# Kernel tuning notes

Hardware: AMD Instinct MI355X
Metric: run time of the kernel (lower is better)

The kernel has to match this reference:

```python
"""One inference step (context pass + denoising step) of a 2-layer hybrid diffusion backbone.

Each layer is a single pre-RMSNorm, adaLN-modulated mixer sub-layer with four parallel head groups
(Hymba-style) that share ONE combined input projection and ONE output projection:
  A: FNet Fourier mixing (4 channel groups x 128, real part of 2-D DFT over (positions, group channels))
  B: PoolFormer multi-scale pooling (4 channel groups, centred windows 2/4/8/16, mean minus token)
  C: differential attention (4 heads, q1/q2/k1/k2 of dim 64, values of dim 128, learned lambda)
  D: Conformer convolution module (GLU -> depthwise conv width 31 -> LayerNorm -> swish -> pointwise)
Every branch is multiplied by its own SiLU gate path before the shared output projection.

Inputs:
  x_prompt  (BATCH, SEQ, D_MODEL)         context tokens of new requests (group i)
  x_sample  (DEC_BATCH, DEC_SEQ, D_MODEL) noisy latent tokens, flattened GRID_W-wide grid (group ii)
  cache_k   (DEC_BATCH, DEPTH, 4, PAST_LEN, 128) cached context keys [k1 | k2] per layer / head
  cache_v   (DEC_BATCH, DEPTH, 4, PAST_LEN, 128) cached context values per layer / head
  c         (DEC_BATCH, D_MODEL) conditioning vector of denoising requests
  c_ctx     (D_MODEL,) learned constant conditioning of context tokens
  weights   stacked over DEPTH (see setup_inputs)
Outputs (tuple):
  y_prompt     (BATCH, SEQ, D_MODEL)
  y_sample     (DEC_BATCH, DEC_SEQ, D_MODEL)
  new_cache_k  (BATCH, DEPTH, 4, SEQ, 128)
  new_cache_v  (BATCH, DEPTH, 4, SEQ, 128)
"""
import math
import jax, jax.numpy as jnp
from jax import lax

D_MODEL = 2048
BATCH = 32
SEQ = 256
DEPTH = 2
DEC_BATCH = 8
DEC_SEQ = 1024
PAST_LEN = 256

GRID_W = 64
D_MIX = D_MODEL
N_MIXERS = 4
D_BRANCH = D_MIX // N_MIXERS
N_FFT_GROUPS = 4
FFT_GROUP = D_BRANCH // N_FFT_GROUPS
POOL_WINDOWS = (2, 4, 8, 16)
POOL_GROUP = D_BRANCH // len(POOL_WINDOWS)
N_ATT_HEADS = 4
DIFF_HEAD = D_BRANCH // (2 * N_ATT_HEADS)
QK_DIM = 2 * DIFF_HEAD
V_DIM = 2 * DIFF_HEAD
N_FREQ = DIFF_HEAD // 4
CONV_WIDTH = 31
ROPE_BASE = 10000.0
EPS = 1e-6
Q_BLOCK = 128
N_IN_CHUNKS = 11
D_IN_PROJ = N_IN_CHUNKS * D_BRANCH


def rmsnorm(x, g):
    xf = x.astype(jnp.float32)
    y = xf * lax.rsqrt(jnp.mean(xf * xf, axis=-1, keepdims=True) + EPS)
    return (y * g.astype(jnp.float32)).astype(x.dtype)


def layernorm(x, g, b):
    xf = x.astype(jnp.float32)
    mu = jnp.mean(xf, axis=-1, keepdims=True)
    var = jnp.mean(jnp.square(xf - mu), axis=-1, keepdims=True)
    y = (xf - mu) * lax.rsqrt(var + EPS)
    return (y * g.astype(jnp.float32) + b.astype(jnp.float32)).astype(x.dtype)


def axial_rope_tables(rows):
    t_row = jnp.repeat(jnp.arange(rows), GRID_W).astype(jnp.float32)
    t_col = jnp.tile(jnp.arange(GRID_W), rows).astype(jnp.float32)
    inv = ROPE_BASE ** (-jnp.arange(N_FREQ, dtype=jnp.float32) / N_FREQ)
    ang = jnp.stack([t_row[:, None] * inv, t_col[:, None] * inv], axis=1)
    return jnp.cos(ang), jnp.sin(ang)


def apply_rope(x, cos, sin):
    xs = x.astype(jnp.float32).reshape(x.shape[:-1] + (2, 2, N_FREQ))
    x1, x2 = xs[..., 0, :], xs[..., 1, :]
    cs, sn = cos[:, None], sin[:, None]
    y = jnp.stack([x1 * cs - x2 * sn, x2 * cs + x1 * sn], axis=-2)
    return y.reshape(x.shape).astype(x.dtype)


def fourier_mix(u, w_f):
    b, s, _ = u.shape
    uf = u.astype(jnp.float32).reshape(b, s, N_FFT_GROUPS, FFT_GROUP)
    mixed = jnp.fft.fft2(uf, axes=(1, 3), norm='ortho').real
    return mixed.reshape(b, s, D_BRANCH).astype(u.dtype) @ w_f


def pool_mix(u, w_pool, pool_scale):
    b, s, _ = u.shape
    uf = u.astype(jnp.float32)
    cs = jnp.pad(jnp.cumsum(uf, axis=1), ((0, 0), (1, 0), (0, 0)))
    t = jnp.arange(s)
    outs = []
    for gi, w in enumerate(POOL_WINDOWS):
        lo = jnp.clip(t - w // 2, 0, s)
        hi = jnp.clip(t - w // 2 + w, 0, s)
        sl = slice(gi * POOL_GROUP, (gi + 1) * POOL_GROUP)
        csg = cs[..., sl]
        mean = (csg[:, hi] - csg[:, lo]) / (hi - lo).astype(jnp.float32)[:, None]
        outs.append(mean - uf[..., sl])
    pooled = jnp.stack(outs, axis=2).astype(u.dtype)
    mixed = jnp.einsum('bsgc,gcd->bsgd', pooled, w_pool)
    return mixed.reshape(b, s, D_BRANCH) * pool_scale


def conv_module(a, g_glu, dw, dw_b, ln_g, ln_b, w_pw):
    u = a * jax.nn.sigmoid(g_glu)
    pad = CONV_WIDTH // 2
    y = lax.conv_general_dilated(u, dw[:, None, :].astype(u.dtype), window_strides=(1,),
                                 padding=[(pad, pad)], dimension_numbers=('NWC', 'WIO', 'NWC'),
                                 feature_group_count=D_BRANCH) + dw_b
    y = jax.nn.silu(layernorm(y, ln_g, ln_b))
    return y @ w_pw


def diff_attention(q, k, v, lam):
    b, h, sq = q.shape[:3]
    nblk = sq // Q_BLOCK
    qb = jnp.moveaxis(q.reshape(b, h, nblk, Q_BLOCK, 2, DIFF_HEAD), 2, 0)

    def block(qi):
        s = jnp.einsum('bhqmd,bhkmd->bhmqk', qi, k,
                       preferred_element_type=jnp.float32) * (DIFF_HEAD ** -0.5)
        p = jax.nn.softmax(s, axis=-1)
        att = p[:, :, 0] - lam * p[:, :, 1]
        return jnp.einsum('bhqk,bhkv->bhqv', att.astype(v.dtype), v)

    ob = lax.map(block, qb)
    return jnp.moveaxis(ob, 0, 2).reshape(b, h, sq, V_DIM)


def trunk_layer(x, cvec, l, p, rope=None, ctx_k=None, ctx_v=None):
    b, s, _ = x.shape
    shift, scale, gate = jnp.split(jax.nn.silu(cvec) @ p['w_mod'][l] + p['b_mod'][l], 3, axis=-1)
    h = rmsnorm(x, p['norm_g'][l]) * (1 + scale) + shift
    (f_x, f_g, p_x, p_g, q, k, v, a_g, c_a, c_b, c_g) = jnp.split(h @ p['w_in'][l], N_IN_CHUNKS, axis=-1)
    y_f = fourier_mix(f_x, p['w_fourier'][l]) * jax.nn.silu(f_g)
    y_p = pool_mix(p_x, p['w_pool'][l], p['pool_scale'][l]) * jax.nn.silu(p_g)
    y_c = conv_module(c_a, c_b, p['conv_dw'][l], p['conv_dw_b'][l], p['conv_ln_g'][l],
                      p['conv_ln_b'][l], p['w_conv_pw'][l]) * jax.nn.silu(c_g)
    q = q.reshape(b, s, N_ATT_HEADS, 2, DIFF_HEAD).transpose(0, 2, 1, 3, 4)
    k = k.reshape(b, s, N_ATT_HEADS, 2, DIFF_HEAD).transpose(0, 2, 1, 3, 4)
    v = v.reshape(b, s, N_ATT_HEADS, V_DIM).transpose(0, 2, 1, 3)
    lam_init = 0.8 - 0.6 * math.exp(-0.3 * l)
    lq1, lk1, lq2, lk2 = p['diff_lambda'][l].astype(jnp.float32)
    lam = jnp.exp(jnp.sum(lq1 * lk1)) - jnp.exp(jnp.sum(lq2 * lk2)) + lam_init
    if rope is None:
        o = diff_attention(q, k, v, lam)
    else:
        cos, sin = rope
        k_all = jnp.concatenate([ctx_k, apply_rope(k, cos, sin)], axis=2)
        v_all = jnp.concatenate([ctx_v, v], axis=2)
        o = diff_attention(apply_rope(q, cos, sin), k_all, v_all, lam)
    o = rmsnorm(o, p['subln_g'][l]) * (1 - lam_init)
    y_a = o.transpose(0, 2, 1, 3).reshape(b, s, D_BRANCH) * jax.nn.silu(a_g)
    y = jnp.concatenate([y_f, y_p, y_a, y_c], axis=-1) @ p['w_out'][l]
    return x + gate * y, k, v


def setup_inputs(seed: int = 0) -> dict:
    key = jax.random.key(seed)
    ks = jax.random.split(key, 24)
    f32 = jnp.float32

    def nrm(k, shape, scale=1.0):
        return jax.random.normal(k, shape, f32) * scale

    return {
        'x_prompt': nrm(ks[0], (BATCH, SEQ, D_MODEL)),
        'x_sample': nrm(ks[1], (DEC_BATCH, DEC_SEQ, D_MODEL)),
        'cache_k': nrm(ks[2], (DEC_BATCH, DEPTH, N_ATT_HEADS, PAST_LEN, QK_DIM)),
        'cache_v': nrm(ks[3], (DEC_BATCH, DEPTH, N_ATT_HEADS, PAST_LEN, V_DIM)),
        'c': nrm(ks[4], (DEC_BATCH, D_MODEL)),
        'c_ctx': nrm(ks[5], (D_MODEL,)),
        'norm_g': 1.0 + nrm(ks[6], (DEPTH, D_MODEL), 0.02),
        'w_mod': nrm(ks[7], (DEPTH, D_MODEL, 3 * D_MODEL), 0.3 * D_MODEL ** -0.5),
        'b_mod': nrm(ks[8], (DEPTH, 3 * D_MODEL), 0.02),
        'w_in': nrm(ks[9], (DEPTH, D_MODEL, D_IN_PROJ), D_MODEL ** -0.5),
        'w_fourier': nrm(ks[10], (DEPTH, D_BRANCH, D_BRANCH), D_BRANCH ** -0.5),
        'w_pool': nrm(ks[11], (DEPTH, len(POOL_WINDOWS), POOL_GROUP, POOL_GROUP), POOL_GROUP ** -0.5),
        'pool_scale': 1.0 + nrm(ks[12], (DEPTH, D_BRANCH), 0.02),
        'diff_lambda': nrm(ks[13], (DEPTH, 4, DIFF_HEAD), 0.1),
        'subln_g': 1.0 + nrm(ks[14], (DEPTH, V_DIM), 0.02),
        'conv_dw': nrm(ks[15], (DEPTH, CONV_WIDTH, D_BRANCH), CONV_WIDTH ** -0.5),
        'conv_dw_b': nrm(ks[16], (DEPTH, D_BRANCH), 0.02),
        'conv_ln_g': 1.0 + nrm(ks[17], (DEPTH, D_BRANCH), 0.02),
        'conv_ln_b': nrm(ks[18], (DEPTH, D_BRANCH), 0.02),
        'w_conv_pw': nrm(ks[19], (DEPTH, D_BRANCH, D_BRANCH), D_BRANCH ** -0.5),
        'w_out': nrm(ks[20], (DEPTH, D_MIX, D_MODEL), D_MIX ** -0.5),
        'final_g': 1.0 + nrm(ks[21], (D_MODEL,), 0.02),
    }


def reference(x_prompt, x_sample, cache_k, cache_v, c, c_ctx, norm_g, w_mod, b_mod, w_in,
              w_fourier, w_pool, pool_scale, diff_lambda, subln_g, conv_dw, conv_dw_b,
              conv_ln_g, conv_ln_b, w_conv_pw, w_out, final_g):
    p = {'norm_g': norm_g, 'w_mod': w_mod, 'b_mod': b_mod, 'w_in': w_in, 'w_fourier': w_fourier,
         'w_pool': w_pool, 'pool_scale': pool_scale, 'diff_lambda': diff_lambda,
         'subln_g': subln_g, 'conv_dw': conv_dw, 'conv_dw_b': conv_dw_b, 'conv_ln_g': conv_ln_g,
         'conv_ln_b': conv_ln_b, 'w_conv_pw': w_conv_pw, 'w_out': w_out}

    x = x_prompt
    ctx_keys, ctx_vals = [], []
    for l in range(DEPTH):
        x, k, v = trunk_layer(x, c_ctx, l, p)
        ctx_keys.append(k.reshape(k.shape[:3] + (QK_DIM,)))
        ctx_vals.append(v)
    y_prompt = rmsnorm(x, final_g)
    new_cache_k = jnp.stack(ctx_keys, axis=1)
    new_cache_v = jnp.stack(ctx_vals, axis=1)

    rows = x_sample.shape[1] // GRID_W
    rope = axial_rope_tables(rows)
    x = x_sample
    for l in range(DEPTH):
        ck = cache_k[:, l]
        ctx_k = ck.reshape(ck.shape[:3] + (2, DIFF_HEAD))
        x, _, _ = trunk_layer(x, c[:, None, :], l, p, rope, ctx_k, cache_v[:, l])
    y_sample = rmsnorm(x, final_g)
    return (y_prompt, y_sample, new_cache_k, new_cache_v)
```

## Files before the change

kernel.hip:

```cpp
#include <hip/hip_runtime.h>
#include <hip/hip_cooperative_groups.h>
#include <stdint.h>
#include <cstdio>
namespace cg = cooperative_groups;

typedef unsigned short bf16_t;
typedef short bf16x8 __attribute__((ext_vector_type(8)));
typedef short s16x4 __attribute__((ext_vector_type(4)));
typedef float f32x4 __attribute__((ext_vector_type(4)));
typedef float f32x2 __attribute__((ext_vector_type(2)));
typedef unsigned u32x4 __attribute__((ext_vector_type(4)));
typedef unsigned u32x2 __attribute__((ext_vector_type(2)));
#define DI __device__ __forceinline__
#define LDSP __attribute__((address_space(3))) void*
#define MFMA16(a, b, c) __builtin_amdgcn_mfma_f32_16x16x32_bf16((a), (b), (c), 0, 0, 0)

constexpr int DM = 2048, NTOK = 16384, NCTX = 8192;
constexpr int LDP = 5120;
constexpr int PC_FX = 0, PC_FG = 512, PC_PX = 1024, PC_PG = 1536, PC_Q = 2048, PC_K = 2560, PC_AG = 3072, PC_CA = 3584, PC_CB = 4096, PC_CG = 4608;
constexpr float EPS = 1e-6f;
constexpr int LDD = 2112;
constexpr int LDZ = 2112;
constexpr int LDC = 576;

// ... 469 lines not shown
#pragma unroll
          for (int j = 0; j < 4; ++j) ncv[(size_t)(s + j) * 128 + dv] = acc[mi][ni][j];
        }
      }
  } else {
    const int chunk = pn >> 1;
    if (dec && (chunk == 4 || chunk == 5)) {
      gemm_main<true, false>(A, 32, (size_t)NTOK * 32, B, 32, (size_t)5632 * 32, DM, acc);
      const f32x4* rope = (const f32x4*)(p.ws + OFF_ROPE);
#pragma unroll
      for (int mi = 0; mi < 8; ++mi) {
        const int s = (m0 - NCTX + wr * 128 + mi * 16 + fr) & 1023;
        const int prow = s >> 6, pcol = s & 63;
#pragma unroll
        for (int ax = 0; ax < 2; ++ax) {
          const int pos = ax ? pcol : prow;
          const f32x4 t0 = rope[pos * 8 + fq * 2], t1 = rope[pos * 8 + fq * 2 + 1];
          const float cs[4] = {t0[0], t0[2], t1[0], t1[2]}, sn[4] = {t0[1], t0[3], t1[1], t1[3]};
#pragma unroll
          for (int j = 0; j < 4; ++j) {
            const float x1 = acc[mi][ax * 2][j], x2 = acc[mi][ax * 2 + 1][j];
            acc[mi][ax * 2][j] = x1 * cs[j] - x2 * sn[j];
            acc[mi][ax * 2 + 1][j] = x2 * cs[j] + x1 * sn[j];
          }
        }
      }
      const int pc0 = nw + 4 * fq;
#pragma unroll
      for (int mi = 0; mi < 8; ++mi) {
        const int m = m0 + wr * 128 + mi * 16 + fr;
#pragma unroll
        for (int ni = 0; ni < 4; ++ni) *(u32x2*)(P + (size_t)m * LDP + pc0 + ni * 16) = pack4(acc[mi][ni]);
      }
    } else {
      gemm_main<true, true>(A, 32, (size_t)NTOK * 32, B, 32, (size_t)5632 * 32, DM, acc);
      const int pc0 = (nw < 3072 ? nw : nw - 512) + 8 * fq;
#pragma unroll
      for (int mi = 0; mi < 8; ++mi) {
        const int m = m0 + wr * 128 + mi * 16 + fr;
#pragma unroll
        for (int q = 0; q < 2; ++q) {
          u32x4 o; const u32x2 a = pack4(acc[mi][2 * q]), b = pack4(acc[mi][2 * q + 1]);
          o[0] = a.x; o[1] = a.y; o[2] = b.x; o[3] = b.y;
          *(u32x4*)(P + (size_t)m * LDP + pc0 + q * 32) = o;
        }
      }
      if (!dec && chunk == 5) {
        const int kc = nw - 2560, h = kc >> 7;
        const int b = m0 >> 8;
        float* nck = p.out + 33554432ull + ((size_t)((b * 2 + l) * 4 + h)) * 32768;
#pragma unroll
        for (int mi = 0; mi < 8; ++mi) {
          const int s = wr * 128 + mi * 16 + fr;
#pragma unroll
          for (int q = 0; q < 2; ++q) {
            float* dst = nck + (size_t)s * 128 + (kc & 127) + q * 32 + 8 * fq;
            *(f32x4*)dst = acc[mi][2 * q]; *(f32x4*)(dst + 4) = acc[mi][2 * q + 1];
          }
        }
      }
    }
  }
}

DI void g1_half_tile(const Params& p, int l, int ht) {
  const int t = 1280 + (ht >> 1), pm = t & 63, pn = t >> 6;
  const int tid = opaque_tid(), lane = tid & 63, wid = tid >> 6, wr = wid >> 2, wc = wid & 3, fr = lane & 15, fq = lane >> 4;
  const int m0 = pm * 256 + (ht & 1) * 128, nw = pn * 256 + wc * 64;
  const bf16_t* A = (const bf16_t*)(p.ws + OFF_H) + (size_t)m0 * 32;
  const bf16_t* B = (const bf16_t*)(p.ws + OFF_WINT) + (size_t)l * 5632 * 2048 + (size_t)pn * 256 * 32;
  bf16_t* P = (bf16_t*)(p.ws + OFF_P);
  f32x4 acc[4][4];
  gemm_main<true, true, 4>(A, 32, (size_t)NTOK * 32, B, 32, (size_t)5632 * 32, DM, acc);
  const int pc0 = (nw - 512) + 8 * fq;
#pragma unroll
  for (int mi = 0; mi < 4; ++mi) {
    const int m = m0 + wr * 64 + mi * 16 + fr;
#pragma unroll
    for (int q = 0; q < 2; ++q) {
      u32x4 o; const u32x2 a = pack4(acc[mi][2 * q]), b = pack4(acc[mi][2 * q + 1]);
      o[0] = a.x; o[1] = a.y; o[2] = b.x; o[3] = b.y;
      *(u32x4*)(P + (size_t)m * LDP + pc0 + q * 32) = o;
    }
  }
}

template <int MI = 8>
DI void gated_gemm_tile(const Params& p, const bf16_t* A, int lda, const bf16_t* B, int ldb, int K, int tok0, int ncol0, int gcol, int ycol, const float* colscale) {
  const int tid = opaque_tid(), lane = tid & 63, wid = tid >> 6, wr = wid >> 2, wc = wid & 3, fr = lane & 15, fq = lane >> 4;
  f32x4 acc[MI][4];
  gemm_main<true, true, MI>(A, lda, 32, B, ldb, 32, K, acc);
  const bf16_t* P = (const bf16_t*)(p.ws + OFF_P);
  bf16_t* Y = (bf16_t*)(p.ws + OFF_H);
#pragma unroll
  for (int q = 0; q < 2; ++q) {
    const int n = ncol0 + wc * 64 + q * 32 + 8 * fq;
    f32x4 cs0 = (f32x4){1.f, 1.f, 1.f, 1.f}, cs1 = cs0;
    if (colscale) { cs0 = *(const f32x4*)(colscale + n); cs1 = *(const f32x4*)(colscale + n + 4); }
#pragma unroll
    for (int mi = 0; mi < MI; ++mi) {
      const int tok = tok0 + wr * (MI * 16) + mi * 16 + fr;
      const u32x4 gw = *(const u32x4*)(P + (size_t)tok * LDP + gcol + n);
      const f32x4 a0 = acc[mi][2 * q], a1 = acc[mi][2 * q + 1];
      u32x4 o;
      o[0] = pack_bf16(a0[0] * cs0[0] * silu_f(bflo(gw[0])), a0[1] * cs0[1] * silu_f(bfhi(gw[0])));
      o[1] = pack_bf16(a0[2] * cs0[2] * silu_f(bflo(gw[1])), a0[3] * cs0[3] * silu_f(bfhi(gw[1])));
      o[2] = pack_bf16(a1[0] * cs1[0] * silu_f(bflo(gw[2])), a1[1] * cs1[1] * silu_f(bfhi(gw[2])));
      o[3] = pack_bf16(a1[2] * cs1[2] * silu_f(bflo(gw[3])), a1[3] * cs1[3] * silu_f(bfhi(gw[3])));
      *(u32x4*)(Y + slab_idx(tok, ycol + n, NTOK)) = o;
    }
  }
}

DI void z_tile(const Params& p, int l, int t) {
  const int pm = t & 63, pn = t >> 6;
  const int tid = opaque_tid(), lane = tid & 63, wid = tid >> 6, wr = wid >> 2, wc = wid & 3, fr = lane & 15, fq = lane >> 4;
  const bf16_t* A = (const bf16_t*)(p.ws + OFF_P) + (size_t)pm * 256 * LDP + PC_FX;
  const bf16_t* B = (const bf16_t*)(p.ws + OFF_WCST) + ((size_t)l * 1024 + pn * 256) * 512;
  f32x4 acc[8][4];
  gemm_main<false, false>(A, LDP, 32, B, 512, 32, 512, acc);
  bf16_t* ZT = (bf16_t*)(p.ws + OFF_ZT);
  const int m0 = pm * 256;
  int S, t0; size_t base;
  if (m0 < NCTX) { S = 256; t0 = 0; base = (size_t)(m0 >> 8) * 262144; }
  else { const int dm = m0 - NCTX; S = 1024; t0 = dm & 1023; base = 32ull * 262144 + (size_t)(dm >> 10) * 512 * LDZ; }
#pragma unroll
  for (int ni = 0; ni < 4; ++ni) {
    const int np = pn * 256 + wc * 64 + ni * 16 + fr, n = np & 511, half = np >> 9;
    bf16_t* row = ZT + base + (size_t)n * (S == 256 ? 512 : LDZ) + half * S + t0;
#pragma unroll
    for (int mi = 0; mi < 8; ++mi) *(u32x2*)(row + wr * 128 + mi * 16 + 4 * fq) = pack4(acc[mi][ni]);
  }
}

DI void out_tile(const Params& p, int l, int t) {
  const int pm = t & 63, pn = t >> 6;
  const int tid = opaque_tid(), lane = tid & 63, wid = tid >> 6, wr = wid >> 2, wc = wid & 3, fr = lane & 15, fq = lane >> 4;
  const bf16_t* A = (const bf16_t*)(p.ws + OFF_H) + (size_t)pm * 256 * 32;
  const bf16_t* B = (const bf16_t*)(p.ws + OFF_WOUTT) + (size_t)l * 2048 * 2048 + (size_t)pn * 256 * 32;
  f32x4 acc[8][4];
  gemm_main<true, true>(A, 32, (size_t)NTOK * 32, B, 32, (size_t)2048 * 32, DM, acc);
  const int m0 = pm * 256;
  const float* gate = (const float*)(p.ws + OFF_MODV) + (size_t)(l * 9 + cvec_of_row(m0)) * 6144 + 4096;
#pragma unroll
  for (int q = 0; q < 2; ++q) {
    const int n = pn * 256 + wc * 64 + q * 32 + 8 * fq;
    const f32x4 g0 = *(const f32x4*)(gate + n), g1 = *(const f32x4*)(gate + n + 4);
#pragma unroll
    for (int mi = 0; mi < 8; ++mi) {
      const int m = m0 + wr * 128 + mi * 16 + fr;
      const float* xin = ((l == 0) ? x_row_l0(p, m) : p.out + (size_t)m * DM) + n;
      const f32x4 x0 = *(const f32x4*)(xin), x1 = *(const f32x4*)(xin + 4);
      float* dst = p.out + (size_t)m * DM + n;
      *(f32x4*)dst = x0 + g0 * acc[mi][2 * q];
      *(f32x4*)(dst + 4) = x1 + g1 * acc[mi][2 * q + 1];
    }
  }
}

DI void seq_of_tok(int tok0, int& S, int& sbase) {
  if (tok0 < NCTX) { S = 256; sbase = tok0 & ~255; } else { S = 1024; sbase = NCTX + ((tok0 - NCTX) & ~1023); }
}

template <int W>
DI void pool_task(const bf16_t* base, int S, int sA, bf16_t* outp) {
  constexpr int HW = W / 2, NR = 7 + W;
  u32x4 rows[NR];
#pragma unroll
  for (int r = 0; r < NR; ++r) {
    const int s = sA - HW + r;
    const bool ok = (s >= 0) && (s < S);
    const u32x4 v = *(const u32x4*)(base + (size_t)min(max(s, 0), S - 1) * LDP);
#pragma unroll
    for (int e = 0; e < 4; ++e) rows[r][e] = ok ? v[e] : 0u;
  }
  float sum[8];
#pragma unroll
  for (int e = 0; e < 8; ++e) sum[e] = 0.f;
#pragma unroll
  for (int r = 0; r < W; ++r)
#pragma unroll
    for (int e = 0; e < 4; ++e) { sum[2 * e] += bflo(rows[r][e]); sum[2 * e + 1] += bfhi(rows[r][e]); }
#pragma unroll
  for (int k = 0; k < 8; ++k) {
    const int s = sA + k;
    const int lo = max(s - HW, 0), hi = min(s - HW + W, S);
    const float inv = 1.f / (float)(hi - lo);
    const u32x4 xv = rows[k + HW];
    u32x4 o4;
#pragma unroll
    for (int e = 0; e < 4; ++e) o4[e] = pack_bf16(sum[2 * e] * inv - bflo(xv[e]), sum[2 * e + 1] * inv - bfhi(xv[e]));
    *(u32x4*)(outp + (size_t)k * 512) = o4;
    if (k < 7) {
#pragma unroll
      for (int e = 0; e < 4; ++e) {
        sum[2 * e] += bflo(rows[k + W][e]) - bflo(rows[k][e]);
        sum[2 * e + 1] += bfhi(rows[k + W][e]) - bfhi(rows[k][e]);
      }
    }
  }
}

DI void pool_item(const Params& p, int t) {
  const int tid = half_tid(), tok0 = t * 32;
  int S, sbase; seq_of_tok(tok0, S, sbase);
  const int g = tid >> 6, run = (tid >> 4) & 3, c0 = g * 128 + (tid & 15) * 8;
  const int sA = tok0 - sbase + run * 8;
  const bf16_t* base = (const bf16_t*)(p.ws + OFF_P) + (size_t)sbase * LDP + PC_PX + c0;
  bf16_t* outp = (bf16_t*)(p.ws + OFF_POOLED) + (size_t)(sbase + sA) * 512 + c0;
  if (g == 0) pool_task<2>(base, S, sA, outp);
  else if (g == 1) pool_task<4>(base, S, sA, outp);
  else if (g == 2) pool_task<8>(base, S, sA, outp);
  else pool_task<16>(base, S, sA, outp);
}

DI void conv_item(const Params& p, int l, int t) {
  const int tid = half_tid(), lane = tid & 63, wid = tid >> 6, tok0 = t * 32;
  int S, sbase; seq_of_tok(tok0, S, sbase);
  const int s0 = tok0 - sbase;
  const bf16_t* P = (const bf16_t*)(p.ws + OFF_P);
  bf16_t* U = (bf16_t*)HSM;
  float* red = (float*)(HSM + 63488);
#pragma unroll 4
  for (int idx = tid; idx < 62 * 64; idx += 256) {
    const int rr = idx >> 6, ch = (idx & 63) * 8, s = s0 - 15 + rr;
    const bool ok = (s >= 0) && (s < S);
    const int sc = min(max(s, 0), S - 1);
    const bf16_t* row = P + (size_t)(sbase + sc) * LDP;
    const u32x4 a = *(const u32x4*)(row + PC_CA + ch), b = *(const u32x4*)(row + PC_CB + ch);
    u32x4 o;
#pragma unroll
    for (int e = 0; e < 4; ++e) { const unsigned v = pack_bf16(bflo(a[e]) * sigmoid_f(bflo(b[e])), bfhi(a[e]) * sigmoid_f(bfhi(b[e]))); o[e] = ok ? v : 0u; }
    *(u32x4*)(U + rr * 512 + ch) = o;
  }
  __syncthreads();
  const int c2 = tid * 2;
  float y0[32], y1[32];
  {
    const f32x2 bb = *(const f32x2*)(SMALLP(p, SM_DWB) + l * 512 + c2);
#pragma unroll
    for (int i = 0; i < 32; ++i) { y0[i] = bb.x; y1[i] = bb.y; }
  }
  const float* dw = SMALLP(p, SM_DW) + (size_t)l * 31 * 512 + c2;
  f32x2 wn = *(const f32x2*)dw;
#pragma unroll 1
  for (int j = 0; j < 31; ++j) {
    const f32x2 w = wn;
    if (j + 1 < 31) wn = *(const f32x2*)(dw + (j + 1) * 512);
    const unsigned wpk = pack_bf16(w.x, w.y), wlo = wpk & 0xffffu, whi = wpk & 0xffff0000u;
    const bf16_t* up = U + j * 512 + c2;
#pragma unroll
    for (int i = 0; i < 32; ++i) {
      const unsigned u = *(const unsigned*)(up + i * 512);
      y0[i] = dot2bf(u, wlo, y0[i]); y1[i] = dot2bf(u, whi, y1[i]);
    }
  }
#pragma unroll
  for (int i = 0; i < 32; ++i) {
    const float s1 = wave_sum_dpp(y0[i] + y1[i]);
    const float s2 = wave_sum_dpp(y0[i] * y0[i] + y1[i] * y1[i]);
    if (lane == 0) { red[(wid * 32 + i) * 2] = s1; red[(wid * 32 + i) * 2 + 1] = s2; }
  }
  __syncthreads();
  const f32x2 lg = *(const f32x2*)(SMALLP(p, SM_LNG) + l * 512 + c2), lb = *(const f32x2*)(SMALLP(p, SM_LNB) + l * 512 + c2);
  bf16_t* out = (bf16_t*)(p.ws + OFF_CONVACT);
#pragma unroll
  for (int i = 0; i < 32; ++i) {
    float s1 = 0.f, s2 = 0.f;
#pragma unroll
    for (int w = 0; w < 4; ++w) { s1 += red[(w * 32 + i) * 2]; s2 += red[(w * 32 + i) * 2 + 1]; }
    const float mean = s1 * (1.f / 512.f), var = s2 * (1.f / 512.f) - mean * mean, rstd = rsqrtf(var + EPS);
    const float a0 = silu_f((y0[i] - mean) * rstd * lg.x + lb.x), a1 = silu_f((y1[i] - mean) * rstd * lg.y + lb.y);
    *(unsigned*)(out + (size_t)(tok0 + i) * 512 + c2) = pack_bf16(a0, a1);
  }
}

DI void attn_item(const Params& p, int l, bool dec, int b, int h, int qt) {
  const int tid = half_tid(), lane = tid & 63, wid = tid >> 6, fr = lane & 15, fq = lane >> 4;
  const int S = dec ? 1024 : 256;
  const int tok0 = dec ? NCTX + b * 1024 : b * 256;
  const int nkt = dec ? 20 : 4, ncache = dec ? 4 : 0;
  const bf16_t* P = (const bf16_t*)(p.ws + OFF_P);
  const float lam_init = (l == 0) ? 0.2f : 0.35550906f;
  float lam;
  {
    const float* dl = SMALLP(p, SM_DLAM) + l * 256;
    const float a = wave_sum(dl[lane] * dl[64 + lane]), c = wave_sum(dl[128 + lane] * dl[192 + lane]);
    lam = __expf(a) - __expf(c) + lam_init;
  }
  const int q0 = qt * 64 + wid * 16;
  bf16x8 qf[2][2];
  {
    const bf16_t* qrow = P + (size_t)(tok0 + q0 + fr) * LDP + PC_Q + h * 128;
#pragma unroll
    for (int m = 0; m < 2; ++m)
#pragma unroll
      for (int ks = 0; ks < 2; ++ks) qf[m][ks] = *(const bf16x8*)(qrow + m * 64 + ks * 32 + fq * 8);
  }
  const size_t blh = (size_t)((b * 2 + l) * 4 + h);
  const bf16_t* kc = (const bf16_t*)(p.ws + OFF_KC) + blh * 32768;
  const bf16_t* vtc = (const bf16_t*)(p.ws + OFF_VTC) + blh * 32768;
  const bf16_t* kn = P + (size_t)tok0 * LDP + PC_K + h * 128;
  const bf16_t* vtn = (const bf16_t*)(p.ws + OFF_VTN) + (dec ? (size_t)32 * 131072 + (size_t)b * 524288 : (size_t)b * 131072) + (size_t)h * 128 * S;
  char* Ks = HSM;
  char* Vs = HSM + 17408;
  u32x4 rk[4], rv[4];
  auto load_tile = [&](int kt) {
    if (kt < ncache) {
#pragma unroll
      for (int i = 0; i < 4; ++i) {
        const int idx = tid + i * 256;
        rk[i] = *(const u32x4*)(kc + (size_t)(kt * 64 + (idx >> 4)) * 128 + (idx & 15) * 8);
        rv[i] = *(const u32x4*)(vtc + (size_t)(idx >> 3) * 256 + kt * 64 + (idx & 7) * 8);
      }
    } else {
      const int kk = (kt - ncache) * 64;
#pragma unroll
      for (int i = 0; i < 4; ++i) {
        const int idx = tid + i * 256;
        rk[i] = *(const u32x4*)(kn + (size_t)(kk + (idx >> 4)) * LDP + (idx & 15) * 8);
        rv[i] = *(const u32x4*)(vtn + (size_t)(idx >> 3) * S + kk + (idx & 7) * 8);
      }
    }
  };
  float m_run[2] = {-INFINITY, -INFINITY}, l_run[2] = {0.f, 0.f};
  f32x4 O[2][8];
#pragma unroll
  for (int m = 0; m < 2; ++m)
#pragma unroll
    for (int d = 0; d < 8; ++d) O[m][d] = (f32x4){0.f, 0.f, 0.f, 0.f};
  const float cexp = 0.125f * 1.4426950408889634f;
  load_tile(0);
#pragma unroll 1
  for (int kt = 0; kt < nkt; ++kt) {
    __syncthreads();
#pragma unroll
    for (int i = 0; i < 4; ++i) {
      const int idx = tid + i * 256;
      *(u32x4*)(Ks + (idx >> 4) * 272 + (idx & 15) * 16) = rk[i];
      *(u32x4*)(Vs + (idx >> 3) * 144 + (idx & 7) * 16) = rv[i];
    }
    __syncthreads();
    if (kt + 1 < nkt) load_tile(kt + 1);
    bf16x8 pf[2][2];
#pragma unroll
    for (int m = 0; m < 2; ++m) {
      f32x4 s[4];
#pragma unroll
      for (int ksub = 0; ksub < 4; ++ksub) {
        f32x4 a = (f32x4){0.f, 0.f, 0.f, 0.f};
#pragma unroll
        for (int ks = 0; ks < 2; ++ks) {
          const bf16x8 kf = *(const bf16x8*)(Ks + (ksub * 16 + fr) * 272 + m * 128 + ks * 64 + fq * 16);
          a = MFMA16(kf, qf[m][ks], a);
        }
        s[ksub] = a;
      }
      float mx = s[0][0];
#pragma unroll
      for (int ksub = 0; ksub < 4; ++ksub)
#pragma unroll
        for (int j = 0; j < 4; ++j) mx = fmaxf(mx, s[ksub][j]);
      mx = xrow_max(mx);
      const float mn = fmaxf(m_run[m], mx);
      const float alpha = __builtin_amdgcn_exp2f((m_run[m] - mn) * cexp);
      m_run[m] = mn;
      float ls = 0.f;
#pragma unroll
      for (int ksub = 0; ksub < 4; ++ksub)
#pragma unroll
        for (int j = 0; j < 4; ++j) { const float e = __builtin_amdgcn_exp2f((s[ksub][j] - mn) * cexp); s[ksub][j] = e; ls += e; }
      l_run[m] = l_run[m] * alpha + ls;
      if (__any(alpha != 1.f)) {
#pragma unroll
        for (int d = 0; d < 8; ++d) O[m][d] *= alpha;
      }
#pragma unroll
      for (int k2 = 0; k2 < 2; ++k2) {
        u32x4 w;
        w[0] = pack_bf16(s[2 * k2][0], s[2 * k2][1]); w[1] = pack_bf16(s[2 * k2][2], s[2 * k2][3]);
        w[2] = pack_bf16(s[2 * k2 + 1][0], s[2 * k2 + 1][1]); w[3] = pack_bf16(s[2 * k2 + 1][2], s[2 * k2 + 1][3]);
        pf[m][k2] = __builtin_bit_cast(bf16x8, w);
      }
      asm volatile("" ::: "memory");
    }
#pragma unroll
    for (int k2 = 0; k2 < 2; ++k2) {
      asm volatile("" ::: "memory");
#pragma unroll
      for (int d = 0; d < 8; ++d) {
        const char* vp = Vs + (d * 16 + fr) * 144 + (k2 * 32 + 4 * fq) * 2;
        const s16x4 lo = *(const s16x4*)vp, hi = *(const s16x4*)(vp + 32);
        const bf16x8 vf = __builtin_shufflevector(lo, hi, 0, 1, 2, 3, 4, 5, 6, 7);
        O[0][d] = MFMA16(vf, pf[0][k2], O[0][d]);
        O[1][d] = MFMA16(vf, pf[1][k2], O[1][d]);
      }
    }
  }
#pragma unroll
  for (int m = 0; m < 2; ++m) l_run[m] = xrow_sum(l_run[m]);
  const float inv1 = 1.f / l_run[0], inv2 = lam / l_run[1];
  float ss = 0.f;
#pragma unroll
  for (int d = 0; d < 8; ++d)
#pragma unroll
    for (int j = 0; j < 4; ++j) { const float o = O[0][d][j] * inv1 - O[1][d][j] * inv2; O[0][d][j] = o; ss += o * o; }
  ss = xrow_sum(ss);
  const float rstd = rsqrtf(ss * (1.f / 128.f) + EPS) * (1.f - lam_init);
  const int tok = tok0 + q0 + fr;
  bf16_t* Y = (bf16_t*)(p.ws + OFF_H);
#pragma unroll
  for (int d = 0; d < 8; ++d) {
    const int dv = d * 16 + 4 * fq;
    const f32x4 g4 = *(const f32x4*)(SMALLP(p, SM_SUBLN) + l * 128 + dv);
    const u32x2 gw = *(const u32x2*)(P + (size_t)tok * LDP + PC_AG + h * 128 + dv);
    f32x4 o;
    o[0] = O[0][d][0] * rstd * g4[0] * silu_f(bflo(gw.x));
    o[1] = O[0][d][1] * rstd * g4[1] * silu_f(bfhi(gw.x));
    o[2] = O[0][d][2] * rstd * g4[2] * silu_f(bflo(gw.y));
    o[3] = O[0][d][3] * rstd * g4[3] * silu_f(bfhi(gw.y));
    *(u32x2*)(Y + slab_idx(tok, 1024 + h * 128 + dv, NTOK)) = pack4(o);
  }
}

__global__ void __launch_bounds__(512, 2) fwd_megakernel(Params p) {
  cg::grid_group grid = cg::this_grid();
  unsigned* sync = (unsigned*)(p.ws + OFF_SYNC);
  unsigned* queues = (unsigned*)(p.ws + OFF_QUEUE);
  if (threadIdx.x == 0) { g_sh[1] = 0u; g_sh[2] = 0u; }
  __syncthreads();
  if (threadIdx.x == 0) (void)xb_add(&sync[XB_XCNT(xb_xcc_id())], 1u);
  if (p.never) grid.sync();
  phase0(p);
  grid_barrier(sync, 0);
  mod_reduce(p);
  grid_barrier(sync, 0);
  for (int l = 0; l < 2; ++l) {
    norm_phase(p, l);
    grid_barrier(sync, 0);
    for (int t = blockIdx.x; t < 1280; t += gridDim.x) g1_tile(p, l, t);
    for (int ht = blockIdx.x; ht < 256; ht += gridDim.x) g1_half_tile(p, l, ht);
    grid_barrier(sync, 0);
    {
      unsigned* q = queues + 64 * (l * 2);
      for (;;) {
        const int it = queue_next(q);
        if (it >= 1280) break;
        const int hf = half_id();
        if (it < 256) { const int a = it * 2 + hf; attn_item(p, l, true, a >> 6, (a >> 4) & 3, a & 15); }
        else if (it < 512) z_tile(p, l, it - 256);
        else if (it < 768) conv_item(p, l, (it - 512) * 2 + hf);
        else if (it < 1024) { const int a = (it - 768) * 2 + hf; attn_item(p, l, false, a >> 4, (a >> 2) & 3, a & 3); }
        else pool_item(p, (it - 1024) * 2 + hf);
      }
    }
    grid_barrier(sync, 0);
    {
      unsigned* q = queues + 64 * (1 + l * 2);
      for (;;) {
        const int it = queue_next(q);
        if (it >= 448) break;
        if (it < 128) {
          const int seq = it >> 4, mh = (it >> 1) & 7, nt = it & 1;
          gated_gemm_tile<4>(p, (const bf16_t*)(p.ws + OFF_DDEC) + (size_t)mh * 128 * LDD, LDD,
                             (const bf16_t*)(p.ws + OFF_ZT) + 32ull * 262144 + (size_t)seq * 512 * LDZ + (size_t)nt * 256 * LDZ, LDZ, 2048,
                             NCTX + seq * 1024 + mh * 128, nt * 256, PC_FG, 0, nullptr);
        } else if (it < 256) {
          const int t = it - 128, pm = t & 63, pn = t >> 6;
          gated_gemm_tile(p, (const bf16_t*)(p.ws + OFF_CONVACT) + (size_t)pm * 256 * 512, 512,
                          (const bf16_t*)(p.ws + OFF_WPWT) + ((size_t)l * 512 + pn * 256) * 512, 512, 512, pm * 256, pn * 256, PC_CG, 1536, nullptr);
        } else if (it < 320) {
          const int t = it - 256, seq = t >> 1, nt = t & 1;
          gated_gemm_tile(p, (const bf16_t*)(p.ws + OFF_DCTX), LDC, (const bf16_t*)(p.ws + OFF_ZT) + (size_t)seq * 262144 + (size_t)nt * 256 * 512, 512, 512,
                          seq * 256, nt * 256, PC_FG, 0, nullptr);
        } else {
          const int t = it - 320, pm = t & 63, pr = t >> 6;
          gated_gemm_tile(p, (const bf16_t*)(p.ws + OFF_POOLED) + (size_t)pm * 256 * 512 + pr * 256, 512,
                          (const bf16_t*)(p.ws + OFF_WPOOLT) + (size_t)(l * 2 + pr) * 65536, 256, 256, pm * 256, pr * 256, PC_PG, 512, SMALLP(p, SM_POOLSC) + l * 512);
        }
      }
    }
    grid_barrier(sync, 0);
    for (int t = blockIdx.x; t < 64 * 8; t += gridDim.x) out_tile(p, l, t);
    grid_barrier(sync, 0);
  }
  final_phase(p);
}

extern "C" void kernel_launch(void* const* d_in, const int* in_sizes, int n_in, void* d_out, int out_size, void* d_ws, size_t ws_size,
                              hipStream_t stream) {
  static int grid_blocks = 0;
  if (!grid_blocks) {
    int dev = 0, cus = 0, per_cu = 0;
    (void)hipGetDevice(&dev);
    (void)hipDeviceGetAttribute(&cus, hipDeviceAttributeMultiprocessorCount, dev);
    (void)hipFuncSetAttribute((const void*)fwd_megakernel, hipFuncAttributeMaxDynamicSharedMemorySize, (int)kDynLds);
    (void)hipOccupancyMaxActiveBlocksPerMultiprocessor(&per_cu, fwd_megakernel, 512, kDynLds);
    if (per_cu > 1) per_cu = 1;
    if (per_cu < 1) per_cu = 1;
    grid_blocks = cus * per_cu;
  }
  Params p{};
  const float** pp = (const float**)&p;
  for (int i = 0; i < 22; ++i) pp[i] = (const float*)d_in[i];
  p.out = (float*)d_out;
  p.ws = (unsigned char*)d_ws;
  (void)hipMemsetAsync(d_ws, 0, ZERO_BYTES, stream);
  void* args[] = {&p};
  hipError_t e = hipLaunchCooperativeKernel((void*)fwd_megakernel, dim3(grid_blocks), dim3(512), args, kDynLds, stream);
  if (e != hipSuccess) fprintf(stderr, "cooperative launch failed: %s (grid %d)\n", hipGetErrorString(e), grid_blocks);
}
```

Before: 1.756 ms.

## Double-buffer attention K/V tiles with direct global-to-LDS loads and XOR swizzle

New measurement: 1.724 ms. Within noise of the previous version (-1.8%).

```diff
diff --git a/kernel.hip b/kernel.hip
--- a/kernel.hip
+++ b/kernel.hip
@@ -795,25 +795,25 @@
   const bf16_t* vtc = (const bf16_t*)(p.ws + OFF_VTC) + blh * 32768;
   const bf16_t* kn = P + (size_t)tok0 * LDP + PC_K + h * 128;
   const bf16_t* vtn = (const bf16_t*)(p.ws + OFF_VTN) + (dec ? (size_t)32 * 131072 + (size_t)b * 524288 : (size_t)b * 131072) + (size_t)h * 128 * S;
-  char* Ks = HSM;
-  char* Vs = HSM + 17408;
-  u32x4 rk[4], rv[4];
-  auto load_tile = [&](int kt) {
-    if (kt < ncache) {
-#pragma unroll
-      for (int i = 0; i < 4; ++i) {
-        const int idx = tid + i * 256;
-        rk[i] = *(const u32x4*)(kc + (size_t)(kt * 64 + (idx >> 4)) * 128 + (idx & 15) * 8);
-        rv[i] = *(const u32x4*)(vtc + (size_t)(idx >> 3) * 256 + kt * 64 + (idx & 7) * 8);
-      }
-    } else {
-      const int kk = (kt - ncache) * 64;
-#pragma unroll
-      for (int i = 0; i < 4; ++i) {
-        const int idx = tid + i * 256;
-        rk[i] = *(const u32x4*)(kn + (size_t)(kk + (idx >> 4)) * LDP + (idx & 15) * 8);
-        rv[i] = *(const u32x4*)(vtn + (size_t)(idx >> 3) * S + kk + (idx & 7) * 8);
-      }
+  char* hb = HSM;
+  const int kkey = lane >> 4, kpc = lane & 15;
+  const int vrow = lane >> 3, vpc = lane & 7;
+  auto issue_tile = [&](int kt, int buf) {
+    char* kb = hb + buf * 32768 + lane * 16;
+    const bf16_t* ksrc; size_t kstride; const bf16_t* vsrc; size_t vstride;
+    if (kt < ncache) { ksrc = kc + (size_t)(kt * 64) * 128; kstride = 128; vsrc = vtc + kt * 64; vstride = 256; }
+    else { const int kk = (kt - ncache) * 64; ksrc = kn + (size_t)kk * LDP; kstride = LDP; vsrc = vtn + kk; vstride = S; }
+#pragma unroll
+    for (int i = 0; i < 4; ++i) {
+      const int pi = wid + 4 * i;
+      const int key = pi * 4 + kkey;
+      __builtin_amdgcn_global_load_lds((const unsigned*)(ksrc + (size_t)key * kstride + ((kpc ^ (key & 15)) * 8)), (LDSP)(kb + pi * 1024), 16, 0, 0);
+    }
+#pragma unroll
+    for (int i = 0; i < 4; ++i) {
+      const int pi = wid + 4 * i;
+      const int dv = pi * 8 + vrow;
+      __builtin_amdgcn_global_load_lds((const unsigned*)(vsrc + (size_t)dv * vstride + ((vpc ^ ((dv >> 1) & 7)) * 8)), (LDSP)(kb + 16384 + pi * 1024), 16, 0, 0);
     }
   };
   float m_run[2] = {-INFINITY, -INFINITY}, l_run[2] = {0.f, 0.f};
@@ -823,18 +823,15 @@
 #pragma unroll
     for (int d = 0; d < 8; ++d) O[m][d] = (f32x4){0.f, 0.f, 0.f, 0.f};
   const float cexp = 0.125f * 1.4426950408889634f;
-  load_tile(0);
+  const int vsw = (fr >> 1) & 7;
+  issue_tile(0, 0);
 #pragma unroll 1
   for (int kt = 0; kt < nkt; ++kt) {
+    asm volatile("s_waitcnt vmcnt(0)" ::: "memory");
     __syncthreads();
-#pragma unroll
-    for (int i = 0; i < 4; ++i) {
-      const int idx = tid + i * 256;
-      *(u32x4*)(Ks + (idx >> 4) * 272 + (idx & 15) * 16) = rk[i];
-      *(u32x4*)(Vs + (idx >> 3) * 144 + (idx & 7) * 16) = rv[i];
-    }
-    __syncthreads();
-    if (kt + 1 < nkt) load_tile(kt + 1);
+    if (kt + 1 < nkt) issue_tile(kt + 1, (kt + 1) & 1);
+    const char* Ks = hb + (kt & 1) * 32768;
+    const char* Vs = Ks + 16384;
     bf16x8 pf[2][2];
 #pragma unroll
     for (int m = 0; m < 2; ++m) {
@@ -844,7 +841,7 @@
         f32x4 a = (f32x4){0.f, 0.f, 0.f, 0.f};
 #pragma unroll
         for (int ks = 0; ks < 2; ++ks) {
-          const bf16x8 kf = *(const bf16x8*)(Ks + (ksub * 16 + fr) * 272 + m * 128 + ks * 64 + fq * 16);
+          const bf16x8 kf = *(const bf16x8*)(Ks + (ksub * 16 + fr) * 256 + (((m * 8 + ks * 4 + fq) ^ fr) * 16));
           a = MFMA16(kf, qf[m][ks], a);
         }
         s[ksub] = a;
@@ -882,8 +879,9 @@
       asm volatile("" ::: "memory");
 #pragma unroll
       for (int d = 0; d < 8; ++d) {
-        const char* vp = Vs + (d * 16 + fr) * 144 + (k2 * 32 + 4 * fq) * 2;
-        const s16x4 lo = *(const s16x4*)vp, hi = *(const s16x4*)(vp + 32);
+        const char* vr = Vs + (d * 16 + fr) * 128 + (fq & 1) * 8;
+        const int c1 = k2 * 4 + (fq >> 1);
+        const s16x4 lo = *(const s16x4*)(vr + ((c1 ^ vsw) * 16)), hi = *(const s16x4*)(vr + (((c1 + 2) ^ vsw) * 16));
         const bf16x8 vf = __builtin_shufflevector(lo, hi, 0, 1, 2, 3, 4, 5, 6, 7);
         O[0][d] = MFMA16(vf, pf[0][k2], O[0][d]);
         O[1][d] = MFMA16(vf, pf[1][k2], O[1][d]);
```
